# Optimization experiments

Hardware: AMD Instinct MI355X
Metric: run time of the kernel (lower is better)

The kernel has to match this reference:

```python
"""Hybrid streaming encoder trunk (DEPTH layers), one inference step for two request groups.

Per layer (pre-norm, plain residual adds):
  h   = RMSNorm(x)
  P   = h @ w_in   (single combined projection; columns = [conv GLU | ret q | ret k | ret v | ret gate | merge gate conv | merge gate ret])
  A   = Conformer conv branch: GLU -> causal depthwise conv (width 31) -> LayerNorm(channels) -> swish -> pointwise to D_MODEL
  B   = RetNet retention branch: rotary q/k, multi-scale per-head decay, chunkwise-recurrent form
        (per-token causal), per-head GroupNorm, swish gate, projection to D_MODEL
  x   = x + (sigmoid(gate_conv) * A + sigmoid(gate_ret) * B) @ w_out
  x   = x + relu(RMSNorm(x) @ w_mlp1)^2 @ w_mlp2
Final RMSNorm.

Inputs:
  x_prompt   (BATCH, SEQ, D_MODEL)        first SEQ frames of new streams, positions 0..SEQ-1
  x_sample   (DEC_BATCH, DEC_SEQ, D_MODEL) next frames of running streams, positions PAST_LEN..PAST_LEN+DEC_SEQ-1
  state_conv (DEPTH, DEC_BATCH, CONV_WIDTH-1, D_CONV)     last 30 depthwise-conv input rows per layer
  state_ret  (DEPTH, DEC_BATCH, RET_HEADS, RET_DK, RET_DV) retention recurrent state per layer
  weights (stacked over DEPTH where per layer).
Returns tuple:
  (y_prompt             (BATCH, SEQ, D_MODEL),
   y_sample             (DEC_BATCH, DEC_SEQ, D_MODEL),
   new_state_conv_prompt (DEPTH, BATCH, CONV_WIDTH-1, D_CONV),
   new_state_ret_prompt  (DEPTH, BATCH, RET_HEADS, RET_DK, RET_DV),
   new_state_conv_sample (DEPTH, DEC_BATCH, CONV_WIDTH-1, D_CONV),
   new_state_ret_sample  (DEPTH, DEC_BATCH, RET_HEADS, RET_DK, RET_DV))
"""
import jax, jax.numpy as jnp
from jax import lax

D_MODEL = 1024
BATCH = 2
SEQ = 8192
DEPTH = 2
DEC_BATCH = 8
DEC_SEQ = 32
PAST_LEN = 4096

CHUNK = 64
D_CONV = D_MODEL
CONV_WIDTH = 31
RET_HEADS = 4
RET_DK = D_MODEL // RET_HEADS
RET_DV = 2 * RET_DK
RET_QK = RET_HEADS * RET_DK
RET_V = RET_HEADS * RET_DV
D_FF = 4 * D_MODEL
ROPE_BASE = 10000.0
RMS_EPS = 1e-6
LN_EPS = 1e-5

OFF_Q = 2 * D_CONV
OFF_K = OFF_Q + RET_QK
OFF_V = OFF_K + RET_QK
OFF_G = OFF_V + RET_V
OFF_GC = OFF_G + RET_V
OFF_GR = OFF_GC + D_MODEL
D_IN = OFF_GR + D_MODEL


def rmsnorm(x, g):
    xf = x.astype(jnp.float32)
    y = xf * lax.rsqrt(jnp.mean(xf * xf, axis=-1, keepdims=True) + RMS_EPS)
    return (y * g.astype(jnp.float32)).astype(x.dtype)


def layernorm(x, g, b):
    xf = x.astype(jnp.float32)
    mu = jnp.mean(xf, axis=-1, keepdims=True)
    var = jnp.mean(jnp.square(xf - mu), axis=-1, keepdims=True)
    y = (xf - mu) * lax.rsqrt(var + LN_EPS)
    return (y * g.astype(jnp.float32) + b.astype(jnp.float32)).astype(x.dtype)


def rope(x, pos):
    dk = x.shape[-1]
    inv_freq = ROPE_BASE ** (-jnp.arange(0, dk, 2, dtype=jnp.float32) / dk)
    ang = pos[:, None] * inv_freq[None, :]
    cos = jnp.cos(ang)[None, :, None, :].astype(x.dtype)
    sin = jnp.sin(ang)[None, :, None, :].astype(x.dtype)
    x1, x2 = x[..., : dk // 2], x[..., dk // 2:]
    return jnp.concatenate([x1 * cos - x2 * sin, x2 * cos + x1 * sin], axis=-1)


def retention_log_decay():
    return jnp.log(1.0 - jnp.exp2(-5.0 - jnp.arange(RET_HEADS, dtype=jnp.float32)))


def retention_seq(q, k, v, S0):
    """Chunkwise-recurrent retention (per-token causal).
    q, k: (B, H, L, dk); v: (B, H, L, dv); S0: (B, H, dk, dv) state holding
    sum_m gamma^(t0-1-m) k_m^T v_m over all frames before the first frame t0.
    Returns o (B, H, L, dv) float32 and the final state (B, H, dk, dv) float32."""
    B, H, L, DK = q.shape
    DV = v.shape[-1]
    c = min(CHUNK, L)
    n_blk = L // c
    lg = retention_log_decay()[:, None, None]
    idx = jnp.arange(c, dtype=jnp.float32)
    diff = idx[:, None] - idx[None, :]
    dmask = jnp.where(diff >= 0, jnp.exp(jnp.maximum(diff, 0.0)[None] * lg), 0.0)
    q_dec = jnp.exp((idx + 1.0)[None, :, None] * lg)
    k_dec = jnp.exp((c - 1.0 - idx)[None, :, None] * lg)
    s_dec = jnp.exp(c * lg)

    def blk(S, qkv):
        qb, kb, vb = qkv
        att = jnp.einsum('bhnd,bhmd->bhnm', qb, kb) * dmask
        o = (jnp.einsum('bhnm,bhme->bhne', att, vb)
             + jnp.einsum('bhnd,bhde->bhne', qb, S) * q_dec)
        S = s_dec * S + jnp.einsum('bhmd,bhme->bhde', kb * k_dec, vb)
        return S, o

    def split(t):
        return jnp.moveaxis(t.astype(jnp.float32).reshape(B, H, n_blk, c, t.shape[-1]), 2, 0)

    S, o = lax.scan(blk, S0.astype(jnp.float32), (split(q), split(k), split(v)))
    o = jnp.moveaxis(o, 0, 2).reshape(B, H, L, DV)
    return o, S


def mixer(h, pos0, conv_state, ret_state, w_in, conv_w, conv_b, conv_ln_g, conv_ln_b,
          w_conv_out, ret_gn_g, w_ret_out, w_out):
    B, L, _ = h.shape
    P = h @ w_in

    a, b = P[..., :D_CONV], P[..., D_CONV:OFF_Q]
    glu = a * jax.nn.sigmoid(b)
    full = jnp.concatenate([conv_state.astype(glu.dtype), glu], axis=1)
    yc = lax.conv_general_dilated(full, conv_w[:, None, :].astype(full.dtype),
                                  window_strides=(1,), padding='VALID',
                                  dimension_numbers=('NWC', 'WIO', 'NWC'),
                                  feature_group_count=D_CONV) + conv_b
    new_conv_state = full[:, -(CONV_WIDTH - 1):, :]
    yc = jax.nn.silu(layernorm(yc, conv_ln_g, conv_ln_b))
    conv_out = yc @ w_conv_out

    pos = pos0 + jnp.arange(L, dtype=jnp.float32)
    q = rope(P[..., OFF_Q:OFF_K].reshape(B, L, RET_HEADS, RET_DK), pos)
    k = rope(P[..., OFF_K:OFF_V].reshape(B, L, RET_HEADS, RET_DK), pos) * (RET_DK ** -0.5)
    v = P[..., OFF_V:OFF_G].reshape(B, L, RET_HEADS, RET_DV)
    o, new_ret_state = retention_seq(q.transpose(0, 2, 1, 3), k.transpose(0, 2, 1, 3),
                                     v.transpose(0, 2, 1, 3), ret_state)
    o = o.transpose(0, 2, 1, 3)
    mu = jnp.mean(o, axis=-1, keepdims=True)
    var = jnp.mean(jnp.square(o - mu), axis=-1, keepdims=True)
    o = ((o - mu) * lax.rsqrt(var + LN_EPS)).reshape(B, L, RET_V)
    o = (o * ret_gn_g.astype(jnp.float32)).astype(h.dtype)
    ret_out = (jax.nn.silu(P[..., OFF_G:OFF_GC]) * o) @ w_ret_out

    g_conv = jax.nn.sigmoid(P[..., OFF_GC:OFF_GR])
    g_ret = jax.nn.sigmoid(P[..., OFF_GR:D_IN])
    out = (g_conv * conv_out + g_ret * ret_out) @ w_out
    return out, new_conv_state, new_ret_state


def trunk(x, pos0, conv_states, ret_states, norm1_g, w_in, conv_w, conv_b, conv_ln_g,
          conv_ln_b, w_conv_out, ret_gn_g, w_ret_out, w_out, norm2_g, w_mlp1, w_mlp2, final_g):
    new_conv, new_ret = [], []
    for l in range(DEPTH):
        m, cs, rs = mixer(rmsnorm(x, norm1_g[l]), pos0, conv_states[l], ret_states[l],
                          w_in[l], conv_w[l], conv_b[l], conv_ln_g[l], conv_ln_b[l],
                          w_conv_out[l], ret_gn_g[l], w_ret_out[l], w_out[l])
        x = x + m
        hm = rmsnorm(x, norm2_g[l]) @ w_mlp1[l]
        x = x + jnp.square(jax.nn.relu(hm)) @ w_mlp2[l]
        new_conv.append(cs)
        new_ret.append(rs.astype(x.dtype))
    return rmsnorm(x, final_g), jnp.stack(new_conv), jnp.stack(new_ret)


def setup_inputs(seed: int = 0) -> dict:
    key = jax.random.key(seed)
    ks = jax.random.split(key, 20)
    f32 = jnp.float32
    nrm = lambda k, s: jax.random.normal(k, s, f32)
    return {
        "x_prompt": nrm(ks[0], (BATCH, SEQ, D_MODEL)),
        "x_sample": nrm(ks[1], (DEC_BATCH, DEC_SEQ, D_MODEL)),
        "state_conv": 0.5 * nrm(ks[2], (DEPTH, DEC_BATCH, CONV_WIDTH - 1, D_CONV)),
        "state_ret": 0.1 * nrm(ks[3], (DEPTH, DEC_BATCH, RET_HEADS, RET_DK, RET_DV)),
        "norm1_g": 1.0 + 0.01 * nrm(ks[4], (DEPTH, D_MODEL)),
        "w_in": nrm(ks[5], (DEPTH, D_MODEL, D_IN)) * D_MODEL ** -0.5,
        "conv_w": nrm(ks[6], (DEPTH, CONV_WIDTH, D_CONV)) * CONV_WIDTH ** -0.5,
        "conv_b": 0.01 * nrm(ks[7], (DEPTH, D_CONV)),
        "conv_ln_g": 1.0 + 0.01 * nrm(ks[8], (DEPTH, D_CONV)),
        "conv_ln_b": 0.01 * nrm(ks[9], (DEPTH, D_CONV)),
        "w_conv_out": nrm(ks[10], (DEPTH, D_CONV, D_MODEL)) * D_CONV ** -0.5,
        "ret_gn_g": 1.0 + 0.01 * nrm(ks[11], (DEPTH, RET_V)),
        "w_ret_out": nrm(ks[12], (DEPTH, RET_V, D_MODEL)) * RET_V ** -0.5,
        "w_out": nrm(ks[13], (DEPTH, D_MODEL, D_MODEL)) * D_MODEL ** -0.5,
        "norm2_g": 1.0 + 0.01 * nrm(ks[14], (DEPTH, D_MODEL)),
        "w_mlp1": nrm(ks[15], (DEPTH, D_MODEL, D_FF)) * D_MODEL ** -0.5,
        "w_mlp2": nrm(ks[16], (DEPTH, D_FF, D_MODEL)) * D_FF ** -0.5,
        "final_g": 1.0 + 0.01 * nrm(ks[17], (D_MODEL,)),
    }


def reference(x_prompt, x_sample, state_conv, state_ret, norm1_g, w_in, conv_w, conv_b,
              conv_ln_g, conv_ln_b, w_conv_out, ret_gn_g, w_ret_out, w_out, norm2_g,
              w_mlp1, w_mlp2, final_g):
    weights = (norm1_g, w_in, conv_w, conv_b, conv_ln_g, conv_ln_b, w_conv_out,
               ret_gn_g, w_ret_out, w_out, norm2_g, w_mlp1, w_mlp2, final_g)
    zc = jnp.zeros((DEPTH, x_prompt.shape[0], CONV_WIDTH - 1, D_CONV), x_prompt.dtype)
    zr = jnp.zeros((DEPTH, x_prompt.shape[0], RET_HEADS, RET_DK, RET_DV), jnp.float32)
    y_prompt, conv_p, ret_p = trunk(x_prompt, 0.0, zc, zr, *weights)
    y_sample, conv_s, ret_s = trunk(x_sample, float(PAST_LEN), state_conv, state_ret, *weights)
    return (y_prompt, y_sample, conv_p, ret_p, conv_s, ret_s)
```

## Files before the change

kernel.hip:

```cpp
#include <hip/hip_runtime.h>
#include <hip/hip_cooperative_groups.h>
#include <cstdio>
#include <cstdint>
namespace cg = cooperative_groups;

#define LAS __attribute__((address_space(3)))
typedef unsigned short bf16_t;
typedef short bf16x8 __attribute__((ext_vector_type(8)));
typedef float f32x4 __attribute__((ext_vector_type(4)));
typedef float f32x2 __attribute__((ext_vector_type(2)));
typedef float f32x16 __attribute__((ext_vector_type(16)));
typedef unsigned u32x4 __attribute__((ext_vector_type(4)));
typedef unsigned u32x2 __attribute__((ext_vector_type(2)));

constexpr int DM = 1024, SEQ = 8192, NPT = 16384, NTOK = 16640, DSEQ = 32, PAST = 4096;
constexpr int DFF = 4096, RV = 2048, CH = 256;
constexpr float RMS_EPS = 1e-6f, LN_EPS = 1e-5f;
constexpr size_t MiB = 1u << 20;
constexpr size_t TILEB = 256 * 1024 * 2;
constexpr size_t WS_STATS = 313 * MiB;
constexpr size_t WS_BAR = 640 * 1024;
constexpr size_t WS_SSQA = 315 * MiB, WS_SSQB = 316 * MiB;
constexpr size_t WS_TAB = 1 * MiB;
constexpr size_t WS_WIN = 9 * MiB;
constexpr size_t WS_WC = 29 * MiB, WS_WR = 31 * MiB, WS_WO = 35 * MiB, WS_WM1 = 37 * MiB, WS_WM2 = 45 * MiB;
constexpr size_t WS_H = 53 * MiB;
constexpr size_t WS_Q = WS_H + 32 * MiB + MiB / 2;
constexpr size_t WS_KB0 = 118 * MiB, WS_KTB0 = 134 * MiB, WS_KB1 = 150 * MiB, WS_KTB1 = 166 * MiB, WS_KS = 182 * MiB, WS_KTS = WS_KS + MiB / 2;
constexpr size_t WS_VTB0 = 183 * MiB, WS_VTB1 = 215 * MiB, WS_VTS = 247 * MiB;
constexpr size_t WS_ATT = 248 * MiB;
constexpr size_t WS_S = 280 * MiB;
constexpr size_t WS_OS = 312 * MiB;
constexpr size_t WS_END = 317 * MiB;
constexpr size_t WS_GLU = WS_Q, WS_T = WS_Q, WS_U = WS_Q, WS_GC = WS_VTB0, WS_GR = WS_VTB0 + 32 * MiB + MiB / 2, WS_YC = WS_ATT;
constexpr size_t WS_OB0 = WS_KB0, WS_OB1 = WS_KB1;
static_assert(WS_Q == 85 * MiB + MiB / 2 && WS_Q + 32 * MiB + MiB / 2 == WS_KB0, "map");
static_assert(WS_U + (size_t)NTOK * DFF * 2 <= WS_END, "map");
constexpr size_t OUT_CONVP = 17039360, OUT_RETP = 17162240, OUT_CONVS = 19259392, OUT_RETS = 19750912;

struct Params { const float* in[18]; float* out; unsigned char* ws; };

typedef __bf16 bf16x2_t __attribute__((ext_vector_type(2)));
__device__ __forceinline__ unsigned cvt_pk_bf16(float lo, float hi) { const f32x2 v = {lo, hi}; return __builtin_bit_cast(unsigned, __builtin_convertvector(v, bf16x2_t)); }
__device__ __forceinline__ float bflo(unsigned w) { return __uint_as_float(w << 16); }
__device__ __forceinline__ float bfhi(unsigned w) { return __uint_as_float(w & 0xffff0000u); }
__device__ __forceinline__ float bf2f(bf16_t v) { return __uint_as_float((unsigned)v << 16); }
__device__ __forceinline__ float lgdec(int h) { return h == 0 ? -0.0317486983145803f : (h == 1 ? -0.015748356968139168f : (h == 2 ? -0.007843177461025893f : -0.003913899321136329f)); }
typedef unsigned long long fx_t;
constexpr float FX_SCALE = 16777216.0f, FX_INV = 1.0f / 16777216.0f;
__device__ __forceinline__ fx_t fx_of(float v) { return (fx_t)(long long)(v * FX_SCALE); }
__device__ __forceinline__ void fx_add(fx_t* p, float v) { atomicAdd(p, fx_of(v)); }
__device__ __forceinline__ float fx_get(fx_t v) { return (float)(long long)v * FX_INV; }
__device__ __forceinline__ float rstd_of(float ssq) { return __builtin_amdgcn_rsqf(ssq * (1.0f / 1024.0f) + RMS_EPS); }
__device__ __forceinline__ float sigm(float x) { return __builtin_amdgcn_rcpf(1.0f + __expf(-x)); }
__device__ __forceinline__ u32x4 pack8(const f32x4 a, const f32x4 b) { u32x4 w; w.x = cvt_pk_bf16(a[0], a[1]); w.y = cvt_pk_bf16(a[2], a[3]); w.z = cvt_pk_bf16(b[0], b[1]); w.w = cvt_pk_bf16(b[2], b[3]); return w; }
__device__ __forceinline__ void unpack8(const u32x4 w, f32x4& a, f32x4& b) { a = (f32x4){bflo(w.x), bfhi(w.x), bflo(w.y), bfhi(w.y)}; b = (f32x4){bflo(w.z), bfhi(w.z), bflo(w.w), bfhi(w.w)}; }
// ... 152 lines not shown
        const int L = i * G + c; if (L >= 256) return false;
        const int h = L & 3, j = (L >> 2) & 31, b = L >> 7;
        u.a2d = 0; u.b2d = 0; u.kind = 0; u.pm = j; u.pn = b; u.aux = h;
        u.a = (const char*)(ws + WS_Q) + ((size_t)(b * SEQ + j * CH) * 1024 + h * 256) * 2;
        u.b = (const char*)(ws + (b ? WS_KB1 : WS_KB0)) + ((size_t)(j * CH) * 1024 + h * 256) * 2;
        return true;
    }
};
struct SchedU {
    int G, c; unsigned char* ws;
    __device__ __forceinline__ bool next(int i, Unit& u) const {
        const int L = i * G + c; if (L >= 512) return false;
        const int pmt = L & 1, h = (L >> 1) & 3, j = (L >> 3) & 31, b = L >> 8;
        u.a2d = 0; u.b2d = 0; u.kind = b; u.pm = j; u.pn = 0; u.aux = h * 2 + pmt;
        u.a = (const char*)(ws + (b ? WS_VTB1 : WS_VTB0)) + ((size_t)(h * 512 + pmt * 256) * SEQ + j * CH) * 2;
        u.b = (const char*)(ws + (b ? WS_KTB1 : WS_KTB0)) + ((size_t)(h * 256) * SEQ + j * CH) * 2;
        return true;
    }
};
struct SchedE {
    int G, c; unsigned char* ws;
    __device__ __forceinline__ bool next(int i, Unit& u) const {
        const int L = i * G + c; if (L >= 512) return false;
        const int pnt = L & 1, h = (L >> 1) & 3, j = (L >> 3) & 31, b = L >> 8;
        u.kind = b; u.pm = j; u.pn = pnt; u.aux = h;
        const char* a1 = (const char*)(ws + WS_ATT) + ((size_t)(b * SEQ + j * CH) * 1024 + h * 256) * 2;
        const char* a2 = (const char*)(ws + WS_Q) + ((size_t)(b * SEQ + j * CH) * 1024 + h * 256) * 2;
        const char* b1 = (const char*)(ws + (b ? WS_VTB1 : WS_VTB0)) + ((size_t)(h * 512 + pnt * 256) * SEQ + j * CH) * 2;
        const char* b2 = (const char*)(s_head(ws, b, h) + (size_t)(pnt * 256) * SEQ + j * CH);
        u.a = a1; u.b = b1; u.a2d = (long)(a2 - a1) - 4 * 128; u.b2d = (long)(b2 - b1) - 4 * 128;
        return true;
    }
};

#define EPI_FENCE asm volatile("" ::: "memory")
#define EPI_ARGS const f32x4 (&acc)[2][2][4][2], const Unit& u, int wr, int wc, int fr, int fq
struct EpiB1 {
    unsigned char* ws;
    __device__ __forceinline__ void operator()(EPI_ARGS) const {
        const f32x2* tab = (const f32x2*)(ws + WS_TAB); const fx_t* ssq = (const fx_t*)(ws + WS_SSQA);
        if (u.kind == 0) {
            const int head = u.pn & 3; const bool isk = u.pn >= 4;
            bf16_t* dst = isk ? k_tile(ws, u.pm) : (bf16_t*)(ws + WS_Q) + (size_t)u.pm * 256 * 1024;
            const float sc = isk ? 0.0625f : 1.0f;
            const __amdgpu_buffer_rsrc_t ktr = __builtin_amdgcn_make_buffer_rsrc((void*)(ws + (u.pm < 32 ? WS_KTB0 : WS_KTB1)), (short)0, (int)(16 * MiB), 0x00020000);
            const int d0 = wc * 32 + fq * 8;
#pragma unroll
// ... 89 lines not shown
            }
    }
};
struct EpiU {
    unsigned char* ws;
    __device__ __forceinline__ void operator()(EPI_ARGS) const {
        bf16_t* dst = s_head(ws, u.kind, u.aux >> 1) + (size_t)((u.aux & 1) * 256) * SEQ + u.pm * CH;
#pragma unroll
        for (int ai = 0; ai < 2; ++ai)
#pragma unroll
            for (int m = 0; m < 4; ++m) {
                bf16_t* rp = dst + (size_t)(ai * 128 + wr * 64 + m * 16 + fr) * SEQ + wc * 32 + fq * 8;
#pragma unroll
                for (int bj = 0; bj < 2; ++bj) *(u32x4*)(rp + bj * 128) = pack8(acc[ai][bj][m][0], acc[ai][bj][m][1]);
                    EPI_FENCE;
            }
    }
};
struct EpiE {
    unsigned char* ws;
    __device__ __forceinline__ void operator()(EPI_ARGS) const {
        const int h = u.aux, b = u.kind; const float lg = lgdec(h);
        bf16_t* dst = (bf16_t*)(ws + (b ? WS_OB1 : WS_OB0)) + (size_t)(u.pm * CH) * 2048 + h * 512 + u.pn * 256;
        fx_t* st = (fx_t*)(ws + WS_STATS) + (size_t)(b * SEQ + u.pm * CH) * 8 + h * 2;
#pragma unroll
        for (int ai = 0; ai < 2; ++ai)
#pragma unroll
            for (int m = 0; m < 4; ++m) {
                const int n = ai * 128 + wr * 64 + m * 16 + fr; const float rs = __expf(lg * (float)(n + 1));
                float s = 0.f, q = 0.f;
#pragma unroll
                for (int bj = 0; bj < 2; ++bj) {
                    const f32x4 v0 = acc[ai][bj][m][0] * rs, v1 = acc[ai][bj][m][1] * rs;
                    s += (v0[0] + v0[1]) + (v0[2] + v0[3]) + (v1[0] + v1[1]) + (v1[2] + v1[3]);
                    q += (v0[0] * v0[0] + v0[1] * v0[1]) + (v0[2] * v0[2] + v0[3] * v0[3]) + (v1[0] * v1[0] + v1[1] * v1[1]) + (v1[2] * v1[2] + v1[3] * v1[3]);
                    *(u32x4*)(dst + (size_t)n * 2048 + bj * 128 + wc * 32 + fq * 8) = pack8(v0, v1);
                }
                s += shx<16>(s); s += shx<32>(s); q += shx<16>(q); q += shx<32>(q);
                if (fq == 0) { fx_add(st + (size_t)n * 8, s); fx_add(st + (size_t)n * 8 + 1, q); }
                EPI_FENCE;
            }
    }
};
struct EpiB2 {
    unsigned char* ws; const float* gn_g;
    __device__ __forceinline__ void operator()(EPI_ARGS) const {
        const fx_t* ssq = (const fx_t*)(ws + WS_SSQA) + (size_t)u.pm * 256;
        float rsr[2][4];
#pragma unroll
        for (int ai = 0; ai < 2; ++ai)
#pragma unroll
            for (int m = 0; m < 4; ++m) rsr[ai][m] = fx_get(ssq[ai * 128 + wr * 64 + m * 16 + fr]);
#pragma unroll
        for (int ai = 0; ai < 2; ++ai)
#pragma unroll
            for (int m = 0; m < 4; ++m) rsr[ai][m] = rstd_of(rsr[ai][m]);
        if (u.pn < 8) {
            bf16_t* dst = (bf16_t*)(ws + WS_GLU) + (size_t)u.pm * 256 * 1024 + u.pn * 128 + wc * 32 + fq * 8;
#pragma unroll
            for (int ai = 0; ai < 2; ++ai)
#pragma unroll
                for (int m = 0; m < 4; ++m) {
                    const int row = ai * 128 + wr * 64 + m * 16 + fr;
                    const float rs = rsr[ai][m];
                    f32x4 a0 = acc[ai][0][m][0] * rs, a1 = acc[ai][0][m][1] * rs; const f32x4 b0 = acc[ai][1][m][0] * rs, b1 = acc[ai][1][m][1] * rs;
#pragma unroll
                    for (int j = 0; j < 4; ++j) { a0[j] *= sigm(b0[j]); a1[j] *= sigm(b1[j]); }
                    *(u32x4*)(dst + (size_t)row * 1024) = pack8(a0, a1);
                    EPI_FENCE;
                }
        } else if (u.pn < 16) {
            const int t = u.pn - 8, head = t >> 1;
            bf16_t* ob = o_tile(ws, u.pm) + t * 256 + wc * 32 + fq * 8;
            const fx_t* st = (const fx_t*)(ws + WS_STATS) + (size_t)u.pm * 256 * 8 + head * 2;
            f32x4 gg[2][2];
#pragma unroll
            for (int bj = 0; bj < 2; ++bj) { const f32x4* gp = (const f32x4*)(gn_g + t * 256 + bj * 128 + wc * 32 + fq * 8); gg[bj][0] = gp[0]; gg[bj][1] = gp[1]; }
#pragma unroll
            for (int aih = 0; aih < 4; ++aih) {
                const int ai = aih >> 1, mb = (aih & 1) * 2;
                f32x2 sqv[4]; u32x4 ov[4][2];
#pragma unroll
                for (int m = mb; m < mb + 2; ++m) {
                    const int row = ai * 128 + wr * 64 + m * 16 + fr;
                    { const fx_t* sp2 = st + (size_t)row * 8; sqv[m] = (f32x2){fx_get(sp2[0]), fx_get(sp2[1])}; }
#pragma unroll
                    for (int bj = 0; bj < 2; ++bj) ov[m][bj] = *(const u32x4*)(ob + (size_t)row * 2048 + bj * 128);
                }
                EPI_FENCE;
#pragma unroll
                for (int m = mb; m < mb + 2; ++m) {
                    const int row = ai * 128 + wr * 64 + m * 16 + fr;
                    const f32x2 sq = sqv[m]; const float rsn = rsr[ai][m];
                    const float mu = sq.x * (1.0f / 512.0f); const float var = fmaxf(sq.y * (1.0f / 512.0f) - mu * mu, 0.f); const float rstd = __builtin_amdgcn_rsqf(var + LN_EPS);
#pragma unroll
                    for (int bj = 0; bj < 2; ++bj) {
                        bf16_t* rp = ob + (size_t)row * 2048 + bj * 128;
                        f32x4 o0, o1; unpack8(ov[m][bj], o0, o1);
                        f32x4 g0 = acc[ai][bj][m][0] * rsn, g1 = acc[ai][bj][m][1] * rsn;
#pragma unroll
                        for (int j = 0; j < 4; ++j) { g0[j] = g0[j] * sigm(g0[j]) * ((o0[j] - mu) * rstd * gg[bj][0][j]); g1[j] = g1[j] * sigm(g1[j]) * ((o1[j] - mu) * rstd * gg[bj][1][j]); }
                        *(u32x4*)rp = pack8(g0, g1);
                    }
                }
                EPI_FENCE;
            }
        } else {
            const int t = (u.pn - 16) & 3;
// ... 147 lines not shown
            titem_store(cur, lane, tv, g0, g1, scr);
            if (!has) break;
            cur = nx; it = nit; g0 = h0; g1 = h1;
#pragma unroll
            for (int i = 0; i < 32; ++i) tv[i] = tn[i];
        }
    }
#undef TI_DECODE
    if (part != 0) { asm volatile("s_waitcnt vmcnt(0) lgkmcnt(0)" ::: "memory"); __syncthreads(); return; }
    if (l == 0) {
        for (int m = gw; m < NTOK; m += NGW) {
            const float* src = m < NPT ? p.in[0] + (size_t)m * 1024 : p.in[1] + (size_t)(m - NPT) * 1024;
            const f32x4* xr = (const f32x4*)src + lane; f32x4 v[4]; float sq = 0.f;
#pragma unroll
            for (int j = 0; j < 4; ++j) { v[j] = xr[64 * j]; sq += (v[j][0] * v[j][0] + v[j][1] * v[j][1]) + (v[j][2] * v[j][2] + v[j][3] * v[j][3]); }
            sq = wave_sum(sq);
            u32x2* o8 = (u32x2*)((bf16_t*)(ws + WS_H) + (size_t)m * 1024) + lane;
#pragma unroll
            for (int j = 0; j < 4; ++j) { u32x2 wv; wv.x = cvt_pk_bf16(v[j][0], v[j][1]); wv.y = cvt_pk_bf16(v[j][2], v[j][3]); o8[64 * j] = wv; }
            if (lane == 0) ((fx_t*)(ws + WS_SSQA))[m] = fx_of(sq);
        }
    }
    { unsigned z = 0u; asm volatile("" : "+v"(z)); unsigned* sb = (unsigned*)(ws + WS_SSQB); for (int i = blockIdx.x * 512 + tid; i < NTOK * 2; i += G * 512) sb[i] = z; }
    { unsigned z = 0u; asm volatile("" : "+v"(z)); unsigned* st = (unsigned*)(ws + WS_STATS); for (int i = blockIdx.x * 512 + tid; i < NTOK * 16; i += G * 512) st[i] = z; }
    {
        f32x2* tab = (f32x2*)(ws + WS_TAB);
        for (int i = blockIdx.x * 512 + tid; i < 8192 * 128; i += G * 512) {
            const int pos = i >> 7, k = i & 127;
            const float inv = powf(10000.0f, -(float)(2 * k) / 256.0f); const float ang = (float)pos * inv;
            float sn, cs; sincosf(ang, &sn, &cs); tab[i] = (f32x2){cs, sn};
        }
    }
}

__device__ __forceinline__ void phase_scan(int wv, const Params& p, int l) {
    int wv_ = wv; asm volatile("" : "+s"(wv_)); int tid = wv_ * 64 + lane_id(); asm volatile("" : "+v"(tid));
    const int gt = blockIdx.x * 512 + tid;
    if (gt >= 2048 * 64) return;
    const int row = gt >> 6, d4 = (gt & 63) * 4, h = row >> 9, e = row & 511;
    const float sd = __expf(lgdec(h) * (float)CH);
#pragma unroll 1
    for (int b = 0; b < 2; ++b) {
        bf16_t* sp = s_head(p.ws, b, h) + (size_t)e * SEQ + d4;
        float a[4] = {0.f, 0.f, 0.f, 0.f};
#pragma unroll 1
        for (int j0 = 0; j0 < 32; j0 += 16) {
            u32x2 w[16];
// ... 47 lines not shown
          for (int c = 0; c < 4; ++c) { f32x4 a, b2; unpack8(vp[c], a, b2); v[8 * c] = a[0]; v[8 * c + 1] = a[1]; v[8 * c + 2] = a[2]; v[8 * c + 3] = a[3]; v[8 * c + 4] = b2[0]; v[8 * c + 5] = b2[1]; v[8 * c + 6] = b2[2]; v[8 * c + 7] = b2[3]; } }
        {
            float* So = p.out + OUT_RETS + ((size_t)((l * 8 + bs) * 4 + h) * 256 + w * 32) * 512 + e;
            const float sd = __expf(lg * 32.0f);
#pragma unroll 4
            for (int dd = 0; dd < 32; ++dd) {
                const u32x4* kr = (const u32x4*)(kT + (size_t)(w * 32 + dd) * 256); float a = s0[dd] * sd;
#pragma unroll
                for (int c4 = 0; c4 < 4; ++c4) { f32x4 k0, k1; unpack8(kr[c4], k0, k1);
                    a += (k0[0] * v[8 * c4] + k0[1] * v[8 * c4 + 1]) + (k0[2] * v[8 * c4 + 2] + k0[3] * v[8 * c4 + 3]) + (k1[0] * v[8 * c4 + 4] + k1[1] * v[8 * c4 + 5]) + (k1[2] * v[8 * c4 + 6] + k1[3] * v[8 * c4 + 7]); }
                So[(size_t)dd * 512] = a;
            }
        }
#pragma unroll 2
        for (int n = 0; n < 32; ++n) {
            const u32x4* qr = (const u32x4*)(q + (size_t)n * 1024 + w * 32); float a = 0.f;
#pragma unroll
            for (int c4 = 0; c4 < 4; ++c4) { f32x4 k0, k1; unpack8(qr[c4], k0, k1);
                a += (k0[0] * s0[8 * c4] + k0[1] * s0[8 * c4 + 1]) + (k0[2] * s0[8 * c4 + 2] + k0[3] * s0[8 * c4 + 3]) + (k1[0] * s0[8 * c4 + 4] + k1[1] * s0[8 * c4 + 5]) + (k1[2] * s0[8 * c4 + 6] + k1[3] * s0[8 * c4 + 7]); }
            red[(w * 32 + n) * 64 + lane] = a * __expf(lg * (float)(n + 1));
        }
        __syncthreads();
        bf16_t* O = (bf16_t*)(ws + WS_OS) + (size_t)(bs * 32) * 2048 + h * 512 + e;
        fx_t* st = (fx_t*)(ws + WS_STATS) + (size_t)(NPT + bs * 32) * 8 + h * 2;
#pragma unroll
        for (int r = 0; r < 4; ++r) {
            const int n = w * 4 + r; float a = 0.f;
#pragma unroll
            for (int ww = 0; ww < 8; ++ww) a += red[(ww * 32 + n) * 64 + lane];
#pragma unroll
            for (int m = 0; m < 32; ++m) a += attL[n * 33 + m] * v[m];
            O[(size_t)n * 2048] = (bf16_t)(cvt_pk_bf16(a, 0.f) & 0xffffu);
            const float s = wave_sum(a), qq = wave_sum(a * a);
            if (lane == 0) { fx_add(st + (size_t)n * 8, s); fx_add(st + (size_t)n * 8 + 1, qq); }
        }
        __syncthreads();
    }
}

__device__ __forceinline__ void phase_conv(int wv, const Params& p, int l, LAS unsigned char* lds) {
    int wv_ = wv; asm volatile("" : "+s"(wv_)); int tid = wv_ * 64 + lane_id(); asm volatile("" : "+v"(tid));
    const int lane = tid & 63, wave = tid >> 6;
    unsigned char* ws = p.ws;
    LAS float* red = (LAS float*)lds;
    const int c0 = tid * 2;
    const float* cw = p.in[6] + (size_t)l * 31 * 1024 + c0;
    float w0[31], w1[31];
// ... 24 lines not shown
          *(unsigned*)((bf16_t*)(ws + WS_YC) + (size_t)(NPT + tok) * 1024 + c0) = cvt_pk_bf16(y0, y1); }
        __syncthreads();
    }
    for (int unit = blockIdx.x; unit < NPT / 16; unit += GG) {
        const int g0 = unit * 16, t0 = g0 & (SEQ - 1), pb = g0 >> 13;
        const bool lastt = (t0 == SEQ - 16);
        const bf16_t* gl = (const bf16_t*)(ws + WS_GLU) + (size_t)g0 * 1024 + c0;
        float* cso = p.out + OUT_CONVP + (size_t)(l * 2 + pb) * 30 * 1024 + c0;
        unsigned xin[46];
#pragma unroll
        for (int r = 0; r < 46; ++r) { const int tt = t0 - 30 + r; const long off = tt >= 0 ? (long)(r - 30) : 0l; xin[r] = *(const unsigned*)(gl + off * 1024); if (tt < 0) xin[r] = 0u; }
        float a0[16], a1[16];
#pragma unroll
        for (int t = 0; t < 16; ++t) { a0[t] = cb.x; a1[t] = cb.y; }
#pragma unroll
        for (int r = 0; r < 46; ++r) {
            const float x0 = bflo(xin[r]), x1 = bfhi(xin[r]);
            if (r >= 16 && lastt) *(f32x2*)(cso + (size_t)(r - 16) * 1024) = (f32x2){x0, x1};
#pragma unroll
            for (int t = 0; t < 16; ++t) { const int j = r - t; if (j >= 0 && j <= 30) { a0[t] += x0 * w0[j]; a1[t] += x1 * w1[j]; } }
        }
#pragma unroll
        for (int t = 0; t < 16; ++t) { const float s = wave_sum(a0[t] + a1[t]), q = wave_sum(a0[t] * a0[t] + a1[t] * a1[t]); if (lane == 0) { red[t * 8 + wave] = s; red[128 + t * 8 + wave] = q; } }
        asm volatile("s_waitcnt lgkmcnt(0)" ::: "memory"); __builtin_amdgcn_s_barrier(); asm volatile("" ::: "memory");
        bf16_t* yo = (bf16_t*)(ws + WS_YC) + (size_t)g0 * 1024 + c0;
#pragma unroll
        for (int t = 0; t < 16; ++t) { float s = 0.f, q = 0.f;
#pragma unroll
            for (int ww = 0; ww < 8; ++ww) { s += red[t * 8 + ww]; q += red[128 + t * 8 + ww]; }
            const float mu = s * (1.0f / 1024.0f); const float var = fmaxf(q * (1.0f / 1024.0f) - mu * mu, 0.f);
            const float rstd = __builtin_amdgcn_rsqf(var + LN_EPS);
            float y0 = (a0[t] - mu) * rstd * lg.x + lb.x, y1 = (a1[t] - mu) * rstd * lg.y + lb.y;
            y0 *= sigm(y0); y1 *= sigm(y1);
            *(unsigned*)(yo + (size_t)t * 1024) = cvt_pk_bf16(y0, y1); }
        asm volatile("s_waitcnt lgkmcnt(0)" ::: "memory"); __builtin_amdgcn_s_barrier(); asm volatile("" ::: "memory");
    }
    asm volatile("s_waitcnt vmcnt(0) lgkmcnt(0)" ::: "memory");
    __syncthreads();
}

__device__ __forceinline__ void phase_rms2(int wv, const Params& p, int l) {
    int wv_ = wv; asm volatile("" : "+s"(wv_)); int tid = wv_ * 64 + lane_id(); asm volatile("" : "+v"(tid));
    const int lane = tid & 63, gw = blockIdx.x * 8 + (tid >> 6), NGW = gdim() * 8;
    const float* g2 = p.in[14] + l * 1024;
    for (int m = gw; m < NTOK; m += NGW) rms_row(p.out + (size_t)m * 1024, g2, (bf16_t*)(p.ws + WS_H) + (size_t)m * 1024, nullptr, lane);
}
__device__ __forceinline__ void phase_final(int wv, const Params& p) {
    int wv_ = wv; asm volatile("" : "+s"(wv_)); int tid = wv_ * 64 + lane_id(); asm volatile("" : "+v"(tid));
    const int lane = tid & 63, gw = blockIdx.x * 8 + (tid >> 6), NGW = gdim() * 8;
    const f32x4* gr = (const f32x4*)p.in[17] + lane; const fx_t* ssq = (const fx_t*)(p.ws + WS_SSQA);
    for (int m = gw; m < NTOK; m += NGW) {
        f32x4* yr = (f32x4*)(p.out + (size_t)m * 1024) + lane; const u32x2* xr = (const u32x2*)((const bf16_t*)(p.ws + WS_H) + (size_t)m * 1024) + lane; const float r = rstd_of(fx_get(ssq[m]));
#pragma unroll
        for (int j = 0; j < 4; ++j) { const u32x2 w = xr[64 * j]; const f32x4 xv = {bflo(w.x), bfhi(w.x), bflo(w.y), bfhi(w.y)}; yr[64 * j] = xv * r * gr[64 * j]; }
    }
}

#define SG_BAR() do { asm volatile("s_waitcnt lgkmcnt(0)" ::: "memory"); __builtin_amdgcn_s_barrier(); asm volatile("" ::: "memory"); } while (0)
template <bool PAIR, class EpiS>
__device__ __forceinline__ void sgemm_phase(int wv, LAS unsigned char* lds, const bf16_t* A, const bf16_t* Wt, int K, int nUnits, const EpiS& epi) {
    int wv_ = wv; asm volatile("" : "+s"(wv_)); int tid = wv_ * 64 + lane_id(); asm volatile("" : "+v"(tid));
// ... 77 lines not shown
                *(unsigned*)k = cvt_pk_bf16(o1[0] * 0.0625f, o1[1] * 0.0625f); *(unsigned*)(k + 128) = cvt_pk_bf16(o2[0] * 0.0625f, o2[1] * 0.0625f);
                const float dec = 0.0625f * __expf(lgdec(head) * (float)(DSEQ - 1 - (rl & 31)));
                bf16_t* kt = (bf16_t*)(ws + WS_KTS) + (size_t)(head * 256 + d) * 256 + rl;
                const unsigned wa = cvt_pk_bf16(o1[0] * dec, o1[1] * dec), wb = cvt_pk_bf16(o2[0] * dec, o2[1] * dec);
                kt[0] = (bf16_t)(wa & 0xffffu); kt[256] = (bf16_t)(wa >> 16); kt[128 * 256] = (bf16_t)(wb & 0xffffu); kt[129 * 256] = (bf16_t)(wb >> 16);
            }
        } else {
            bf16_t* vt = (bf16_t*)(ws + WS_VTS) + (size_t)(n - 2048) * 256 + rl;
            const unsigned wa = cvt_pk_bf16(x1[0], x1[1]), wb = cvt_pk_bf16(x2[0], x2[1]);
            vt[0] = (bf16_t)(wa & 0xffffu); vt[256] = (bf16_t)(wa >> 16); vt[128 * 256] = (bf16_t)(wb & 0xffffu); vt[129 * 256] = (bf16_t)(wb >> 16);
        }
    }
};
struct SEpiB2 {
    unsigned char* ws; const float* gn_g;
    __device__ __forceinline__ void operator()(int rl, int n, const float (&y1)[2], const float (&y2)[2]) const {
        const float rs_ = rstd_of(fx_get(((const fx_t*)(ws + WS_SSQA))[NPT + rl]));
        const float x1[2] = {y1[0] * rs_, y1[1] * rs_}, x2[2] = {y2[0] * rs_, y2[1] * rs_};
        if (n < 2048) {
            bf16_t* o = (bf16_t*)(ws + WS_GLU) + (size_t)(NPT + rl) * 1024 + (n >> 8) * 128 + (n & 127);
            *(unsigned*)o = cvt_pk_bf16(x1[0] * sigm(x2[0]), x1[1] * sigm(x2[1]));
        } else if (n < 4096) {
            const int col = n - 2048, head = col >> 9;
            const fx_t* sp2 = (const fx_t*)(ws + WS_STATS) + (size_t)(NPT + rl) * 8 + head * 2; const f32x2 sq = {fx_get(sp2[0]), fx_get(sp2[1])};
            const float mu = sq.x * (1.0f / 512.0f); const float var = fmaxf(sq.y * (1.0f / 512.0f) - mu * mu, 0.f); const float rstd = __builtin_amdgcn_rsqf(var + LN_EPS);
            bf16_t* o = (bf16_t*)(ws + WS_OS) + (size_t)rl * 2048 + col;
            const unsigned oa = *(const unsigned*)o, ob = *(const unsigned*)(o + 128);
            const f32x2 ga = *(const f32x2*)(gn_g + col), gb = *(const f32x2*)(gn_g + col + 128);
            *(unsigned*)o = cvt_pk_bf16(x1[0] * sigm(x1[0]) * ((bflo(oa) - mu) * rstd * ga.x), x1[1] * sigm(x1[1]) * ((bfhi(oa) - mu) * rstd * ga.y));
            *(unsigned*)(o + 128) = cvt_pk_bf16(x2[0] * sigm(x2[0]) * ((bflo(ob) - mu) * rstd * gb.x), x2[1] * sigm(x2[1]) * ((bfhi(ob) - mu) * rstd * gb.y));
        } else {
            bf16_t* o = (bf16_t*)(ws + (n < 5120 ? WS_GC : WS_GR)) + (size_t)(NPT + rl) * 1024 + ((n - 4096) & 1023);
            *(unsigned*)o = cvt_pk_bf16(sigm(x1[0]), sigm(x1[1])); *(unsigned*)(o + 128) = cvt_pk_bf16(sigm(x2[0]), sigm(x2[1]));
        }
    }
};
template <int MODE, bool PAIR> struct SEpiEW {
    unsigned char* ws; float* x; fx_t* ssq;
    __device__ __forceinline__ void operator()(SEPI_ARGS) const {
        const size_t row = (size_t)(NPT + rl);
        if (MODE == 0) {
            const bf16_t* g = (const bf16_t*)(ws + WS_GC) + row * 1024 + n; bf16_t* t = (bf16_t*)(ws + WS_T) + row * 1024 + n;
            const unsigned ga = *(const unsigned*)g, gb = *(const unsigned*)(g + 128);
            *(unsigned*)t = cvt_pk_bf16(x1[0] * bflo(ga), x1[1] * bfhi(ga)); if (PAIR) *(unsigned*)(t + 128) = cvt_pk_bf16(x2[0] * bflo(gb), x2[1] * bfhi(gb));
        } else if (MODE == 1) {
            const bf16_t* g = (const bf16_t*)(ws + WS_GR) + row * 1024 + n; bf16_t* t = (bf16_t*)(ws + WS_T) + row * 1024 + n;
            const unsigned ga = *(const unsigned*)g, gb = *(const unsigned*)(g + 128), ta = *(const unsigned*)t, tb = *(const unsigned*)(t + 128);
// ... 96 lines not shown
    if (wv == 0) stw[lane_id()] = 0u;
    __syncthreads();
    XcdBarrier xbar = xcd_barrier_post((unsigned*)(ws + WS_BAR), stw, wv);
    if (p.ws == nullptr) grid.sync();
#define GSYNC() xcd_barrier(xbar, wv)
#pragma unroll 1
    for (int l = 0; l < 2; ++l) {
        phase0(wv, p, l, lds, 0);
        GSYNC();
        {
            SchedB1 S{G, LCV, (const char*)(ws + WS_H), (const char*)(ws + WS_WIN)}; EpiB1 E{ws};
            pg8::gemm_phase(wv, lds, pg8::Gemm{1024, 16, 1024, 1024}, S, E);
            sgemm_phase<true>(wv, lds, (const bf16_t*)(ws + WS_H) + (size_t)NPT * 1024, (const bf16_t*)(ws + WS_WIN), 1024, 8 * 64, SEpiB1{ws});
        }
        GSYNC();
        {
            { SchedAtt S{G, LCV, ws}; EpiAtt E{ws}; pg8::gemm_phase(wv, lds, pg8::Gemm{256, 4, 1024, 1024}, S, E); }
            { SchedU S{G, LCV, ws}; EpiU E{ws}; pg8::gemm_phase(wv, lds, pg8::Gemm{256, 4, SEQ, SEQ}, S, E); }
            phase_sret(wv, p, l, lds);
            GSYNC();
            phase_scan(wv, p, l);
            GSYNC();
            { SchedE S{G, LCV, ws}; EpiE E{ws}; pg8::gemm_phase(wv, lds, pg8::Gemm{512, 4, 1024, SEQ}, S, E); }
            GSYNC();
        }
        {
            SchedN S{G, LCV, 24, 0, (const char*)(ws + WS_H), (const char*)(ws + WS_WIN) + (size_t)16 * TILEB, TILEB, ws, TILEB};
            EpiB2 E{ws, p.in[11] + l * 2048};
            pg8::gemm_phase(wv, lds, pg8::Gemm{1024, 16, 1024, 1024}, S, E);
            sgemm_phase<true>(wv, lds, (const bf16_t*)(ws + WS_H) + (size_t)NPT * 1024, (const bf16_t*)(ws + WS_WIN) + (size_t)4096 * 1024, 1024, 8 * 96, SEpiB2{ws, p.in[11] + l * 2048});
        }
        GSYNC();
        phase0(wv, p, l, lds, 1);
        phase_conv(wv, p, l, lds);
        GSYNC();
        { SchedN S{G, LCV, 4, 0, (const char*)(ws + WS_YC), (const char*)(ws + WS_WC), TILEB, ws, TILEB}; EpiEW<0> E{ws, p.out, nullptr}; pg8::gemm_phase(wv, lds, pg8::Gemm{1024, 16, 1024, 1024}, S, E); }
        sgemm_phase<false>(wv, lds, (const bf16_t*)(ws + WS_YC) + (size_t)NPT * 1024, (const bf16_t*)(ws + WS_WC), 1024, 8 * 32, SEpiEW<0, false>{ws, p.out, nullptr});
        { SchedN S{G, LCV, 4, 1, nullptr, (const char*)(ws + WS_WR), 2 * TILEB, ws, 0}; EpiEW<1> E{ws, p.out, nullptr}; pg8::gemm_phase(wv, lds, pg8::Gemm{2048, 32, 2048, 2048}, S, E); }
        sgemm_phase<false>(wv, lds, (const bf16_t*)(ws + WS_OS), (const bf16_t*)(ws + WS_WR), 2048, 8 * 32, SEpiEW<1, false>{ws, p.out, nullptr});
        GSYNC();
        { SchedN S{G, LCV, 4, 0, (const char*)(ws + WS_T), (const char*)(ws + WS_WO), TILEB, ws, TILEB}; EpiEW<2> E{ws, p.out, (fx_t*)(ws + WS_SSQB)}; pg8::gemm_phase(wv, lds, pg8::Gemm{1024, 16, 1024, 1024}, S, E); }
        sgemm_phase<false>(wv, lds, (const bf16_t*)(ws + WS_T) + (size_t)NPT * 1024, (const bf16_t*)(ws + WS_WO), 1024, 8 * 32, SEpiEW<2, false>{ws, p.out, (fx_t*)(ws + WS_SSQB)});
        GSYNC();
        { SchedN S{G, LCV, 16, 0, (const char*)(ws + WS_H), (const char*)(ws + WS_WM1), TILEB, ws, TILEB}; EpiEW<3> E{ws, p.out, (fx_t*)(ws + WS_SSQB)}; pg8::gemm_phase(wv, lds, pg8::Gemm{1024, 16, 1024, 1024}, S, E); }
        sgemm_phase<true>(wv, lds, (const bf16_t*)(ws + WS_H) + (size_t)NPT * 1024, (const bf16_t*)(ws + WS_WM1), 1024, 8 * 64, SEpiEW<3, true>{ws, p.out, (fx_t*)(ws + WS_SSQB)});
        GSYNC();
// ... 30 lines not shown
```

Before: 2.395 ms.

## Replace fixed-point atomic GroupNorm stats with per-block slot reduction

The retention output GEMM epilogue used to accumulate per-row sum and sum-of-squares with 64-bit fixed-point atomics into a global stats buffer. It now writes per-wave partials into per-block slots, and the schedule is permuted so each block owns one (batch, chunk, head) tile across both column halves. A small in-block reduction then sums the partials into a float stats array. This removes the atomics and the zeroing of the large stats buffer, which is now sized only for the decode tokens. The scheme depends on each block handling exactly the expected units (grid of 256), and the change also swaps some manual barriers for __syncthreads in the conv phase.

Measured after the change: 2.301 ms. 3.9% less time.

```diff
diff --git a/kernel.hip b/kernel.hip
--- a/kernel.hip
+++ b/kernel.hip
@@ -18,9 +18,11 @@
 constexpr float RMS_EPS = 1e-6f, LN_EPS = 1e-5f;
 constexpr size_t MiB = 1u << 20;
 constexpr size_t TILEB = 256 * 1024 * 2;
+constexpr size_t WS_STATF = 313 * MiB + MiB / 2;
+constexpr size_t WS_SLOTS = 314 * MiB;
 constexpr size_t WS_STATS = 313 * MiB;
 constexpr size_t WS_BAR = 640 * 1024;
-constexpr size_t WS_SSQA = 315 * MiB, WS_SSQB = 316 * MiB;
+constexpr size_t WS_SSQA = 318 * MiB, WS_SSQB = 319 * MiB;
 constexpr size_t WS_TAB = 1 * MiB;
 constexpr size_t WS_WIN = 9 * MiB;
 constexpr size_t WS_WC = 29 * MiB, WS_WR = 31 * MiB, WS_WO = 35 * MiB, WS_WM1 = 37 * MiB, WS_WM2 = 45 * MiB;
@@ -31,7 +33,7 @@
 constexpr size_t WS_ATT = 248 * MiB;
 constexpr size_t WS_S = 280 * MiB;
 constexpr size_t WS_OS = 312 * MiB;
-constexpr size_t WS_END = 317 * MiB;
+constexpr size_t WS_END = 320 * MiB;
 constexpr size_t WS_GLU = WS_Q, WS_T = WS_Q, WS_U = WS_Q, WS_GC = WS_VTB0, WS_GR = WS_VTB0 + 32 * MiB + MiB / 2, WS_YC = WS_ATT;
 constexpr size_t WS_OB0 = WS_KB0, WS_OB1 = WS_KB1;
 static_assert(WS_Q == 85 * MiB + MiB / 2 && WS_Q + 32 * MiB + MiB / 2 == WS_KB0, "map");
@@ -230,7 +232,7 @@
     int G, c; unsigned char* ws;
     __device__ __forceinline__ bool next(int i, Unit& u) const {
         const int L = i * G + c; if (L >= 512) return false;
-        const int pnt = L & 1, h = (L >> 1) & 3, j = (L >> 3) & 31, b = L >> 8;
+        const int idx = L & 255, pnt = L >> 8, h = idx & 3, j = (idx >> 2) & 31, b = idx >> 7;
         u.kind = b; u.pm = j; u.pn = pnt; u.aux = h;
         const char* a1 = (const char*)(ws + WS_ATT) + ((size_t)(b * SEQ + j * CH) * 1024 + h * 256) * 2;
         const char* a2 = (const char*)(ws + WS_Q) + ((size_t)(b * SEQ + j * CH) * 1024 + h * 256) * 2;
@@ -366,7 +368,7 @@
     __device__ __forceinline__ void operator()(EPI_ARGS) const {
         const int h = u.aux, b = u.kind; const float lg = lgdec(h);
         bf16_t* dst = (bf16_t*)(ws + (b ? WS_OB1 : WS_OB0)) + (size_t)(u.pm * CH) * 2048 + h * 512 + u.pn * 256;
-        fx_t* st = (fx_t*)(ws + WS_STATS) + (size_t)(b * SEQ + u.pm * CH) * 8 + h * 2;
+        float* sl = (float*)(ws + WS_SLOTS) + (size_t)blockIdx.x * 4096 + (u.pn * 4 + wc) * 2;
 #pragma unroll
         for (int ai = 0; ai < 2; ++ai)
 #pragma unroll
@@ -381,7 +383,7 @@
                     *(u32x4*)(dst + (size_t)n * 2048 + bj * 128 + wc * 32 + fq * 8) = pack8(v0, v1);
                 }
                 s += shx<16>(s); s += shx<32>(s); q += shx<16>(q); q += shx<32>(q);
-                if (fq == 0) { fx_add(st + (size_t)n * 8, s); fx_add(st + (size_t)n * 8 + 1, q); }
+                if (fq == 0) *(f32x2*)(sl + (size_t)n * 16) = (f32x2){s, q};
                 EPI_FENCE;
             }
     }
@@ -416,7 +418,7 @@
         } else if (u.pn < 16) {
             const int t = u.pn - 8, head = t >> 1;
             bf16_t* ob = o_tile(ws, u.pm) + t * 256 + wc * 32 + fq * 8;
-            const fx_t* st = (const fx_t*)(ws + WS_STATS) + (size_t)u.pm * 256 * 8 + head * 2;
+            const float* st = (const float*)(ws + WS_STATF) + (size_t)u.pm * 256 * 8 + head * 2;
             f32x4 gg[2][2];
 #pragma unroll
             for (int bj = 0; bj < 2; ++bj) { const f32x4* gp = (const f32x4*)(gn_g + t * 256 + bj * 128 + wc * 32 + fq * 8); gg[bj][0] = gp[0]; gg[bj][1] = gp[1]; }
@@ -427,7 +429,7 @@
 #pragma unroll
                 for (int m = mb; m < mb + 2; ++m) {
                     const int row = ai * 128 + wr * 64 + m * 16 + fr;
-                    { const fx_t* sp2 = st + (size_t)row * 8; sqv[m] = (f32x2){fx_get(sp2[0]), fx_get(sp2[1])}; }
+                    sqv[m] = *(const f32x2*)(st + (size_t)row * 8);
 #pragma unroll
                     for (int bj = 0; bj < 2; ++bj) ov[m][bj] = *(const u32x4*)(ob + (size_t)row * 2048 + bj * 128);
                 }
@@ -621,7 +623,7 @@
         }
     }
     { unsigned z = 0u; asm volatile("" : "+v"(z)); unsigned* sb = (unsigned*)(ws + WS_SSQB); for (int i = blockIdx.x * 512 + tid; i < NTOK * 2; i += G * 512) sb[i] = z; }
-    { unsigned z = 0u; asm volatile("" : "+v"(z)); unsigned* st = (unsigned*)(ws + WS_STATS); for (int i = blockIdx.x * 512 + tid; i < NTOK * 16; i += G * 512) st[i] = z; }
+    { unsigned z = 0u; asm volatile("" : "+v"(z)); unsigned* st = (unsigned*)(ws + WS_STATS); for (int i = blockIdx.x * 512 + tid; i < 256 * 16; i += G * 512) st[i] = z; }
     {
         f32x2* tab = (f32x2*)(ws + WS_TAB);
         for (int i = blockIdx.x * 512 + tid; i < 8192 * 128; i += G * 512) {
@@ -715,7 +717,7 @@
         }
         __syncthreads();
         bf16_t* O = (bf16_t*)(ws + WS_OS) + (size_t)(bs * 32) * 2048 + h * 512 + e;
-        fx_t* st = (fx_t*)(ws + WS_STATS) + (size_t)(NPT + bs * 32) * 8 + h * 2;
+        fx_t* st = (fx_t*)(ws + WS_STATS) + (size_t)(bs * 32) * 8 + h * 2;
 #pragma unroll
         for (int r = 0; r < 4; ++r) {
             const int n = w * 4 + r; float a = 0.f;
@@ -786,7 +788,7 @@
         }
 #pragma unroll
         for (int t = 0; t < 16; ++t) { const float s = wave_sum(a0[t] + a1[t]), q = wave_sum(a0[t] * a0[t] + a1[t] * a1[t]); if (lane == 0) { red[t * 8 + wave] = s; red[128 + t * 8 + wave] = q; } }
-        asm volatile("s_waitcnt lgkmcnt(0)" ::: "memory"); __builtin_amdgcn_s_barrier(); asm volatile("" ::: "memory");
+        __syncthreads();
         bf16_t* yo = (bf16_t*)(ws + WS_YC) + (size_t)g0 * 1024 + c0;
 #pragma unroll
         for (int t = 0; t < 16; ++t) { float s = 0.f, q = 0.f;
@@ -797,10 +799,8 @@
             float y0 = (a0[t] - mu) * rstd * lg.x + lb.x, y1 = (a1[t] - mu) * rstd * lg.y + lb.y;
             y0 *= sigm(y0); y1 *= sigm(y1);
             *(unsigned*)(yo + (size_t)t * 1024) = cvt_pk_bf16(y0, y1); }
-        asm volatile("s_waitcnt lgkmcnt(0)" ::: "memory"); __builtin_amdgcn_s_barrier(); asm volatile("" ::: "memory");
-    }
-    asm volatile("s_waitcnt vmcnt(0) lgkmcnt(0)" ::: "memory");
-    __syncthreads();
+        __syncthreads();
+    }
 }
 
 __device__ __forceinline__ void phase_rms2(int wv, const Params& p, int l) {
@@ -924,7 +924,7 @@
             *(unsigned*)o = cvt_pk_bf16(x1[0] * sigm(x2[0]), x1[1] * sigm(x2[1]));
         } else if (n < 4096) {
             const int col = n - 2048, head = col >> 9;
-            const fx_t* sp2 = (const fx_t*)(ws + WS_STATS) + (size_t)(NPT + rl) * 8 + head * 2; const f32x2 sq = {fx_get(sp2[0]), fx_get(sp2[1])};
+            const fx_t* sp2 = (const fx_t*)(ws + WS_STATS) + (size_t)rl * 8 + head * 2; const f32x2 sq = {fx_get(sp2[0]), fx_get(sp2[1])};
             const float mu = sq.x * (1.0f / 512.0f); const float var = fmaxf(sq.y * (1.0f / 512.0f) - mu * mu, 0.f); const float rstd = __builtin_amdgcn_rsqf(var + LN_EPS);
             bf16_t* o = (bf16_t*)(ws + WS_OS) + (size_t)rl * 2048 + col;
             const unsigned oa = *(const unsigned*)o, ob = *(const unsigned*)(o + 128);
@@ -1067,6 +1067,16 @@
             phase_scan(wv, p, l);
             GSYNC();
             { SchedE S{G, LCV, ws}; EpiE E{ws}; pg8::gemm_phase(wv, lds, pg8::Gemm{512, 4, 1024, SEQ}, S, E); }
+            {
+                const int t_ = wv * 64 + lane_id(), row_ = t_ >> 1, which_ = t_ & 1, idx_ = (int)blockIdx.x, h_ = idx_ & 3, j_ = (idx_ >> 2) & 31, b_ = idx_ >> 7;
+                if (idx_ < 256) {
+                    const float* sl_ = (const float*)(ws + WS_SLOTS) + (size_t)idx_ * 4096 + row_ * 16 + which_;
+                    float a_ = 0.f;
+#pragma unroll
+                    for (int k_ = 0; k_ < 8; ++k_) a_ += sl_[k_ * 2];
+                    ((float*)(ws + WS_STATF))[(size_t)(b_ * SEQ + j_ * CH + row_) * 8 + h_ * 2 + which_] = a_;
+                }
+            }
             GSYNC();
         }
         {
```
